# Performance work log

Measured on AMD Instinct MI355X. Metric: run time of the kernel, lower is better.

## Reference

```python
"""Two layers of a hybrid autoregressive decoder trunk with parallel gated token mixers.

Per layer (pre-RMSNorm everywhere, residual stream x of shape (BATCH, SEQ, D_MODEL)):
  x = x + 1/2 * SwiGLU_1(rmsnorm(x))                      (macaron first half)
  h = rmsnorm(x); one combined projection h @ w_in gives q/k/v of every head group of every
      mixer, the FoX forget-gate logits and the four per-channel branch-gate logits
  A: differential attention (4 heads, QK-norm, shared T5 relative bias)
  B: stick-breaking attention (6 heads, no softmax, no positional encoding, strictly causal)
  C: forgetting attention (6 heads, QK-norm, cumulative log-forget bias)
  D: dilated sliding-window attention, 3 head groups (window,dilation) = (128,1),(512,4),(2048,16),
     strided key gather, outputs of the groups merged by their softmax denominators (QK-norm, T5 bias)
  each branch -> D_MODEL via its own projection; merged = sum_i sigmoid(gate_i) * branch_i;
  x = x + merged @ w_out
  x = x + 1/2 * SwiGLU_2(rmsnorm(x))                      (macaron second half)
Inputs: x (BATCH, SEQ, D_MODEL) float32 plus parameters (leading DEPTH axis for per-layer ones,
rel_table (32, 10) shared by all layers). Output: (BATCH, SEQ, D_MODEL).
"""
import math
import jax, jax.numpy as jnp
from jax import lax
import numpy as np

D_MODEL = 1024
BATCH = 16
SEQ = 2048
DEPTH = 2

HEAD_DIM = 64
Q_BLOCK = 128
SCALE = HEAD_DIM ** -0.5
A_HEADS = 4
B_HEADS = 6
C_HEADS = 6
D_PAIRS = ((128, 1), (512, 4), (2048, 16))
D_GROUPS = len(D_PAIRS)
D_HEADS_PER_GROUP = 2
D_HEADS = D_GROUPS * D_HEADS_PER_GROUP
N_BRANCH = 4
FFN_HIDDEN = 2816
REL_BUCKETS = 32
REL_MAX_DIST = 128
REL_HEADS = A_HEADS + D_HEADS
RMS_EPS = 1e-6
NEG_INF = -1e30
IN_SPLITS = (
    A_HEADS * 2 * HEAD_DIM, A_HEADS * 2 * HEAD_DIM, A_HEADS * 2 * HEAD_DIM,
    B_HEADS * HEAD_DIM, B_HEADS * HEAD_DIM, B_HEADS * HEAD_DIM,
    C_HEADS * HEAD_DIM, C_HEADS * HEAD_DIM, C_HEADS * HEAD_DIM, C_HEADS,
    D_HEADS * HEAD_DIM, D_HEADS * HEAD_DIM, D_HEADS * HEAD_DIM,
    N_BRANCH * D_MODEL,
)
D_IN = sum(IN_SPLITS)
BRANCH_WIDTHS = (A_HEADS * 2 * HEAD_DIM, B_HEADS * HEAD_DIM, C_HEADS * HEAD_DIM, D_HEADS_PER_GROUP * HEAD_DIM)


def _offsets(sizes):
    return [int(v) for v in np.cumsum(sizes)[:-1]]


def rms_norm(x, g):
    xf = x.astype(jnp.float32)
    y = xf * lax.rsqrt(jnp.mean(xf * xf, axis=-1, keepdims=True) + RMS_EPS)
    return (y * g.astype(jnp.float32)).astype(x.dtype)


def swiglu(h, w_i, w_o):
    gate, up = jnp.split(h @ w_i, 2, axis=-1)
    return (jax.nn.silu(gate) * up) @ w_o


def split_heads(t, n):
    b, s, _ = t.shape
    return t.reshape(b, s, n, -1).transpose(0, 2, 1, 3)


def merge_heads(t):
    b, h, s, d = t.shape
    return t.transpose(0, 2, 1, 3).reshape(b, s, h * d)


def rel_bucket(n):
    max_exact = REL_BUCKETS // 2
    nf = jnp.maximum(n, 1).astype(jnp.float32)
    large = max_exact + (jnp.log(nf / max_exact) / math.log(REL_MAX_DIST / max_exact)
                         * (REL_BUCKETS - max_exact)).astype(jnp.int32)
    large = jnp.minimum(large, REL_BUCKETS - 1)
    return jnp.where(n < max_exact, n, large)


def causal_rel_bias(table, q0, kv_len):
    n = (q0 + jnp.arange(Q_BLOCK))[:, None] - jnp.arange(kv_len)[None, :]
    return jnp.moveaxis(table[rel_bucket(jnp.maximum(n, 0))], -1, 0).astype(jnp.float32)


def causal_mask(q0, kv_len, strict):
    t = (q0 + jnp.arange(Q_BLOCK))[:, None]
    s = jnp.arange(kv_len)[None, :]
    return s < t if strict else s <= t


def sweep_blocks(block_fn, seq):
    return jnp.concatenate([block_fn(i * Q_BLOCK, (i + 1) * Q_BLOCK) for i in range(seq // Q_BLOCK)], axis=2)


def diff_attention(q, k, v, q_gain, k_gain, lam_vecs, subln_gain, rel_table, lam_init):
    b, s, _ = q.shape
    q = rms_norm(q.reshape(b, s, A_HEADS, 2, HEAD_DIM), q_gain).transpose(0, 3, 2, 1, 4)
    k = rms_norm(k.reshape(b, s, A_HEADS, 2, HEAD_DIM), k_gain).transpose(0, 3, 2, 1, 4)
    v = split_heads(v, A_HEADS)
    lv = lam_vecs.astype(jnp.float32)
    lam = jnp.exp(jnp.sum(lv[0] * lv[1])) - jnp.exp(jnp.sum(lv[2] * lv[3])) + lam_init

    def block(q0, kv_len):
        sc = jnp.einsum('bmhqd,bmhkd->bmhqk', q[:, :, :, q0:q0 + Q_BLOCK], k[:, :, :, :kv_len],
                        preferred_element_type=jnp.float32) * SCALE + causal_rel_bias(rel_table, q0, kv_len)
        p = jax.nn.softmax(jnp.where(causal_mask(q0, kv_len, False), sc, NEG_INF), axis=-1)
        w = p[:, 0] - lam * p[:, 1]
        return jnp.einsum('bhqk,bhkd->bhqd', w.astype(v.dtype), v[:, :, :kv_len])

    o = sweep_blocks(block, s)
    o = rms_norm(o, subln_gain) * (1.0 - lam_init)
    return merge_heads(o)


def stick_breaking_attention(q, k, v):
    b, s, _ = q.shape
    q, k, v = split_heads(q, B_HEADS), split_heads(k, B_HEADS), split_heads(v, B_HEADS)

    def block(q0, kv_len):
        z = jnp.einsum('bhqd,bhkd->bhqk', q[:, :, q0:q0 + Q_BLOCK], k[:, :, :kv_len],
                       preferred_element_type=jnp.float32) * SCALE
        mask = causal_mask(q0, kv_len, True)
        u = jnp.where(mask, jax.nn.log_sigmoid(-z), 0.0)
        tail = lax.cumsum(u, axis=3, reverse=True) - u
        a = jnp.where(mask, jnp.exp(jax.nn.log_sigmoid(z) + tail), 0.0)
        return jnp.einsum('bhqk,bhkd->bhqd', a.astype(v.dtype), v[:, :, :kv_len])

    return merge_heads(sweep_blocks(block, s))


def forgetting_attention(q, k, v, f_logit, f_bias, q_gain, k_gain):
    b, s, _ = q.shape
    q = rms_norm(q.reshape(b, s, C_HEADS, HEAD_DIM), q_gain).transpose(0, 2, 1, 3)
    k = rms_norm(k.reshape(b, s, C_HEADS, HEAD_DIM), k_gain).transpose(0, 2, 1, 3)
    v = split_heads(v, C_HEADS)
    log_f = jax.nn.log_sigmoid((f_logit + f_bias).astype(jnp.float32))
    cum = jnp.cumsum(log_f, axis=1).transpose(0, 2, 1)

    def block(q0, kv_len):
        sc = jnp.einsum('bhqd,bhkd->bhqk', q[:, :, q0:q0 + Q_BLOCK], k[:, :, :kv_len],
                        preferred_element_type=jnp.float32) * SCALE
        sc = sc + cum[:, :, q0:q0 + Q_BLOCK, None] - cum[:, :, None, :kv_len]
        p = jax.nn.softmax(jnp.where(causal_mask(q0, kv_len, False), sc, NEG_INF), axis=-1)
        return jnp.einsum('bhqk,bhkd->bhqd', p.astype(v.dtype), v[:, :, :kv_len])

    return merge_heads(sweep_blocks(block, s))


def dilated_attention(q, k, v, q_gain, k_gain, rel_table):
    b, s, _ = q.shape
    shape5 = (b, s, D_GROUPS, D_HEADS_PER_GROUP, HEAD_DIM)
    q = rms_norm(q.reshape(shape5), q_gain)
    k = rms_norm(k.reshape(shape5), k_gain)
    v = v.reshape(shape5)
    outs, lses = [], []
    for g, (window, dilation) in enumerate(D_PAIRS):
        dist = dilation * jnp.arange(window // dilation + 1)
        bias = rel_table[rel_bucket(dist)][:, g * D_HEADS_PER_GROUP:(g + 1) * D_HEADS_PER_GROUP]
        bias = bias.T.astype(jnp.float32)
        qg, kg, vg = q[:, :, g], k[:, :, g], v[:, :, g]

        def block(q0):
            pos = q0 + jnp.arange(Q_BLOCK)[:, None] - dist[None, :]
            valid = pos >= 0
            idx = jnp.maximum(pos, 0)
            kb = jnp.take(kg, idx, axis=1)
            vb = jnp.take(vg, idx, axis=1)
            qb = lax.dynamic_slice_in_dim(qg, q0, Q_BLOCK, axis=1)
            sc = jnp.einsum('bqhd,bqkhd->bhqk', qb, kb, preferred_element_type=jnp.float32) * SCALE
            sc = jnp.where(valid, sc + bias[None, :, None, :], NEG_INF)
            m = jnp.max(sc, axis=-1, keepdims=True)
            e = jnp.exp(sc - m)
            l = jnp.sum(e, axis=-1, keepdims=True)
            o = jnp.einsum('bhqk,bqkhd->bqhd', (e / l).astype(vg.dtype), vb)
            lse = (m + jnp.log(l))[..., 0].transpose(0, 2, 1)
            return o, lse

        o, lse = lax.map(block, jnp.arange(s // Q_BLOCK) * Q_BLOCK)
        outs.append(o.transpose(1, 0, 2, 3, 4).reshape(b, s, D_HEADS_PER_GROUP, HEAD_DIM))
        lses.append(lse.transpose(1, 0, 2, 3).reshape(b, s, D_HEADS_PER_GROUP))
    alpha = jax.nn.softmax(jnp.stack(lses), axis=0)
    o = jnp.sum(alpha[..., None] * jnp.stack(outs).astype(jnp.float32), axis=0)
    return o.reshape(b, s, -1).astype(v.dtype)


def setup_inputs(seed: int = 0) -> dict:
    key = jax.random.key(seed)
    ks = iter(jax.random.split(key, 32))
    L, D = DEPTH, D_MODEL

    def nrm(shape, scale):
        return jax.random.normal(next(ks), shape, jnp.float32) * scale

    def gain(shape):
        return 1.0 + nrm(shape, 0.02)

    return {
        'x': nrm((BATCH, SEQ, D), 1.0),
        'rel_table': nrm((REL_BUCKETS, REL_HEADS), 0.2),
        'ffn1_norm': gain((L, D)),
        'ffn1_w_in': nrm((L, D, 2 * FFN_HIDDEN), D ** -0.5),
        'ffn1_w_out': nrm((L, FFN_HIDDEN, D), FFN_HIDDEN ** -0.5),
        'mix_norm': gain((L, D)),
        'w_in': nrm((L, D, D_IN), D ** -0.5),
        'gate_bias': nrm((L, N_BRANCH * D), 0.02),
        'forget_bias': 2.0 + nrm((L, C_HEADS), 0.1),
        'a_q_norm': gain((L, HEAD_DIM)),
        'a_k_norm': gain((L, HEAD_DIM)),
        'a_lambda': nrm((L, 4, HEAD_DIM), 0.1),
        'a_subln': gain((L, 2 * HEAD_DIM)),
        'c_q_norm': gain((L, HEAD_DIM)),
        'c_k_norm': gain((L, HEAD_DIM)),
        'd_q_norm': gain((L, HEAD_DIM)),
        'd_k_norm': gain((L, HEAD_DIM)),
        'w_branch': jnp.concatenate([nrm((L, w, D), w ** -0.5) for w in BRANCH_WIDTHS], axis=1),
        'w_out': nrm((L, D, D), D ** -0.5),
        'ffn2_norm': gain((L, D)),
        'ffn2_w_in': nrm((L, D, 2 * FFN_HIDDEN), D ** -0.5),
        'ffn2_w_out': nrm((L, FFN_HIDDEN, D), FFN_HIDDEN ** -0.5),
    }


def reference(x, rel_table, ffn1_norm, ffn1_w_in, ffn1_w_out, mix_norm, w_in, gate_bias, forget_bias,
              a_q_norm, a_k_norm, a_lambda, a_subln, c_q_norm, c_k_norm, d_q_norm, d_k_norm,
              w_branch, w_out, ffn2_norm, ffn2_w_in, ffn2_w_out):
    b, s, _ = x.shape
    in_idx = _offsets(IN_SPLITS)
    br_idx = _offsets(BRANCH_WIDTHS)
    for l in range(DEPTH):
        x = x + 0.5 * swiglu(rms_norm(x, ffn1_norm[l]), ffn1_w_in[l], ffn1_w_out[l])
        h = rms_norm(x, mix_norm[l])
        (aq, ak, av, bq, bk, bv, cq, ck, cv, cf, dq, dk, dv, gl) = jnp.split(h @ w_in[l], in_idx, axis=-1)
        lam_init = 0.8 - 0.6 * math.exp(-0.3 * l)
        oa = diff_attention(aq, ak, av, a_q_norm[l], a_k_norm[l], a_lambda[l], a_subln[l],
                            rel_table[:, :A_HEADS], lam_init)
        ob = stick_breaking_attention(bq, bk, bv)
        oc = forgetting_attention(cq, ck, cv, cf, forget_bias[l], c_q_norm[l], c_k_norm[l])
        od = dilated_attention(dq, dk, dv, d_q_norm[l], d_k_norm[l], rel_table[:, A_HEADS:])
        wa, wb, wc, wd = jnp.split(w_branch[l], br_idx, axis=0)
        gates = jax.nn.sigmoid(gl + gate_bias[l]).reshape(b, s, N_BRANCH, D_MODEL)
        merged = (gates[:, :, 0] * (oa @ wa) + gates[:, :, 1] * (ob @ wb)
                  + gates[:, :, 2] * (oc @ wc) + gates[:, :, 3] * (od @ wd))
        x = x + merged @ w_out[l]
        x = x + 0.5 * swiglu(rms_norm(x, ffn2_norm[l]), ffn2_w_in[l], ffn2_w_out[l])
    return x
```

## Files before the change

kernel.hip:

```cpp
#include <hip/hip_runtime.h>
#include <hip/hip_cooperative_groups.h>
#include <cstdio>
#include <cstdint>
#include <cmath>
namespace cg = cooperative_groups;
namespace pg8 {
#define PG8_LAS __attribute__((address_space(3)))
typedef unsigned short bf16_t;
typedef short bf16x8 __attribute__((ext_vector_type(8)));
typedef float f32x4 __attribute__((ext_vector_type(4)));
typedef unsigned u32x4 __attribute__((ext_vector_type(4)));
constexpr int BM = 256, BK = 64, HALF = 128, HTB = HALF * BK * 2  , STAGE_BYTES = 8 * HTB, NXCD = 8, WGM = 8;

__host__ __device__ __forceinline__ int lds_byte(int r, int c) { const int st = (r >> 4) * 2 + (c >> 5), rr = r & 15, cc = c & 31, ob = rr * 64 + cc * 2; return st * 1024 + (ob ^ (((ob >> 9) & 1) << 5)); }
__host__ __device__ __forceinline__ void stage_rc(int b, int& R, int& C) { const int st = b / 1024, sb = b % 1024, swz = sb ^ (((sb >> 9) & 1) << 5); R = (st >> 1) * 16 + swz / 64; C = (st & 1) * 32 + (swz % 64) / 2; }
__host__ __device__ __forceinline__ int perm32(int rho) { const int n = rho >> 4, i = rho & 15; return 8 * (i >> 2) + 4 * n + (i & 3); }

struct Unit { int pm, pn; };
struct Gemm { const bf16_t* A; const bf16_t* Bt; int M, N, K; };

struct StaticOrder {
    int nM, nN, nwg, G, c;
    __host__ __device__ void init(int M, int N, int G_, int c_) { nM = M / BM; nN = N / BM; nwg = nM * nN; G = G_; c = c_; }
    __host__ __device__ bool next(int i, Unit& u) const {
// ... 535 lines not shown
#pragma unroll
        for (int i = 0; i < 16; ++i) {
            const int j0 = k0 + (i & 3) + 8 * (i >> 2) + 4 * h, n0 = t - j0, n1 = n0 - 32;
            const float b0 = lut[min(max(n0, 0), 128)], b1 = lut[min(max(n1, 0), 128)];
            const bool v0 = (n0 >= 0) && (n0 <= W) && ((n0 & dmask) == 0), v1 = (n1 >= 0) && (n1 <= W) && ((n1 & dmask) == 0);
            s0[i] = v0 ? s0[i] + b0 : NINF; s1[i] = v1 ? s1[i] + b1 : NINF;
        }
    }
    float ps = 0.f;
#pragma unroll
    for (int i = 0; i < 16; ++i) { s0[i] = fexp2(s0[i]); s1[i] = fexp2(s1[i]); ps += s0[i] + s1[i]; }
    l += ps;
}

__device__ __forceinline__ void stick_block(f32x16& s, float& Rr, int t, int kbase, int h, bool diag) {
    float u[16], gs[4], pg[4];
#pragma unroll
    for (int i = 0; i < 16; ++i) {
        const float z = s[i];
        const float sp = fmaxf(z, 0.f) + flog2(1.0f + fexp2(-fabsf(z)));
        const int j = kbase + (i & 3) + 8 * (i >> 2) + 4 * h;
        const bool valid = !diag || (j < t);
        u[i] = valid ? -sp : 0.f;
        s[i] = valid ? (z - sp) : -__builtin_inff();
    }
#pragma unroll
    for (int c = 0; c < 4; ++c) { gs[c] = (u[4 * c] + u[4 * c + 1]) + (u[4 * c + 2] + u[4 * c + 3]); pg[c] = __shfl_xor(gs[c], 32); }
    float run = Rr;
#pragma unroll
    for (int c = 3; c >= 0; --c) {
        float tl = run + ((h == 0) ? pg[c] : 0.f);
#pragma unroll
        for (int jj = 3; jj >= 0; --jj) { const int i = 4 * c + jj; const float a = fexp2(s[i] + tl); tl += u[i]; s[i] = a; }
        run += gs[c] + pg[c];
    }
    Rr = run;
}

template <int KIND  , int DV>
__device__ __forceinline__ void attn_pass(LAS unsigned char* L, const bf16* Qp, int qpitch, const bf16* Kp, int kpitch, const bf16* Vp, int vpitch,
                                          int q0w, int t_lo, int t_hi, f32x16 (&o)[DV / 32], const float bnd, float& l, float& Rr,
                                          const LAS float* lut, const LAS float* cb, int W, int dmask, const int tid, const bool wave_on = true) {
    const int lane = tid & 63, r = lane & 31, h = lane >> 5;
    const int t = q0w + r, qlo = q0w, qhi = wave_on ? q0w + 31 : -1;
    bf16x8 qf[4];
#pragma unroll
    for (int ks = 0; ks < 4; ++ks) qf[ks] = *(const bf16x8*)(Qp + (unsigned)((wave_on ? t : 0) * qpitch + 16 * ks + 8 * h));
    TileRegs<DV> TA, TB;
    __syncthreads();
    tile_load<DV>(TA, Kp, kpitch, Vp, vpitch, t_hi * 64, tid);
    tile_store<DV>(TA, L + AL_KS0, L + AL_VT0, tid);
    if (t_hi - 1 >= t_lo) tile_load<DV>(TA, Kp, kpitch, Vp, vpitch, (t_hi - 1) * 64, tid);
    float rowshift = 0.f;
    if (KIND == 1) rowshift = -cb[t] - bnd;
    int buf = 0;
#define ATTN_STEP(TCUR, TNXT)                                                                                                          \
    {                                                                                                                                   \
        __syncthreads();                                                                                                                \
        if (tt - 2 >= t_lo) tile_load<DV>(TNXT, Kp, kpitch, Vp, vpitch, (tt - 2) * 64, tid);                                            \
        const int k0 = tt * 64;                                                                                                         \
        bool active = (k0 <= qhi);                                                                                                      \
        if (KIND == 2) active = active && (k0 + 63 >= qlo - W);                                                                         \
        if (active) {                                                                                                                   \
            LAS unsigned char* ks = L + (buf ? AL_KS1 : AL_KS0);                                                                        \
            LAS unsigned char* vt = L + (buf ? AL_VT1 : AL_VT0);                                                                        \
            f32x16 s0, s1;                                                                                                              \
            _Pragma("unroll") for (int i = 0; i < 16; ++i) { s0[i] = 0.f; s1[i] = 0.f; }                                                \
            _Pragma("unroll") for (int kk = 0; kk < 4; ++kk) {                                                                          \
                const bf16x8 a0 = *(const LAS bf16x8*)(ks + (r * KPITCH + 16 * kk + 8 * h) * 2);                                        \
                const bf16x8 a1 = *(const LAS bf16x8*)(ks + ((32 + r) * KPITCH + 16 * kk + 8 * h) * 2);                                 \
                s0 = MFMA32(a0, qf[kk], s0); s1 = MFMA32(a1, qf[kk], s1);                                                               \
            }                                                                                                                           \
            if (KIND == 3) {                                                                                                            \
                const bool diag = (k0 + 63 >= qlo);                                                                                     \
                stick_block(s1, Rr, t, k0 + 32, h, diag);                                                                               \
                stick_block(s0, Rr, t, k0, h, diag);                                                                                    \
            } else {                                                                                                                    \
                softmax_tile<KIND>(s0, s1, l, t, k0, h, qlo, lut, cb, W, dmask, rowshift);                                              \
            }                                                                                                                           \
            _Pragma("unroll") for (int st = 0; st < 2; ++st) {                                                                          \
                const bf16x8 pb = pack8(s0, st);                                                                                        \
                _Pragma("unroll") for (int db = 0; db < DV / 32; ++db) o[db] = MFMA32(vfrag<DV>(vt, 32 * db, 16 * st + 4 * h, lane), pb, o[db]);      \
            }                                                                                                                           \
            _Pragma("unroll") for (int st = 0; st < 2; ++st) {                                                                          \
                const bf16x8 pb = pack8(s1, st);                                                                                        \
                _Pragma("unroll") for (int db = 0; db < DV / 32; ++db) o[db] = MFMA32(vfrag<DV>(vt, 32 * db, 32 + 16 * st + 4 * h, lane), pb, o[db]); \
            }                                                                                                                           \
        }                                                                                                                               \
        if (tt - 1 >= t_lo) tile_store<DV>(TCUR, L + (buf ? AL_KS0 : AL_KS1), L + (buf ? AL_VT0 : AL_VT1), tid);                        \
        buf ^= 1;                                                                                                                       \
    }
    for (int tt = t_hi; tt >= t_lo; tt -= 2) {
        ATTN_STEP(TA, TB)
        if (tt - 1 < t_lo) break;
        { const int tt_save = tt; (void)tt_save; }
        tt -= 1;
        ATTN_STEP(TB, TA)
        tt += 1;
    }
#undef ATTN_STEP
}

__device__ __forceinline__ void qk_tile(LAS unsigned char* ks, const bf16x8 (&qf)[4], int r, int h, f32x16& s0, f32x16& s1) {
    bf16x8 kf[8];
#pragma unroll
    for (int kk = 0; kk < 4; ++kk) {
        kf[2 * kk]     = *(const LAS bf16x8*)(ks + (r * KPITCH + 16 * kk + 8 * h) * 2);
        kf[2 * kk + 1] = *(const LAS bf16x8*)(ks + ((32 + r) * KPITCH + 16 * kk + 8 * h) * 2);
    }
#pragma unroll
    for (int i = 0; i < 16; ++i) { s0[i] = 0.f; s1[i] = 0.f; }
#pragma unroll
    for (int kk = 0; kk < 4; ++kk) { s0 = MFMA32(kf[2 * kk], qf[kk], s0); s1 = MFMA32(kf[2 * kk + 1], qf[kk], s1); }
}
__device__ __forceinline__ void pv_tile(LAS unsigned char* vt, const f32x16& s0, const f32x16& s1, int h, int lane, f32x16 (&o)[2]) {
#pragma unroll
    for (int st = 0; st < 2; ++st) {
        const bf16x8 pb = pack8(s0, st);
#pragma unroll
        for (int db = 0; db < 2; ++db) o[db] = MFMA32(vfrag<64>(vt, 32 * db, 16 * st + 4 * h, lane), pb, o[db]);
    }
#pragma unroll
    for (int st = 0; st < 2; ++st) {
        const bf16x8 pb = pack8(s1, st);
#pragma unroll
        for (int db = 0; db < 2; ++db) o[db] = MFMA32(vfrag<64>(vt, 32 * db, 32 + 16 * st + 4 * h, lane), pb, o[db]);
    }
}
template <int KIND  >
__device__ __forceinline__ void score_tile(f32x16& s0, f32x16& s1, float& l, float& Rr, int t, int k0, int h, int qlo, const LAS float* lut, const LAS float* cb, int W, int dmask, float rowshift) {
    if (KIND == 3) { const bool diag = (k0 + 63 >= qlo); stick_block(s1, Rr, t, k0 + 32, h, diag); stick_block(s0, Rr, t, k0, h, diag); }
    else softmax_tile<KIND>(s0, s1, l, t, k0, h, qlo, lut, cb, W, dmask, rowshift);
}

template <int KIND  >
__device__ __forceinline__ void attn_pass2(LAS unsigned char* L, const bf16* Qp, int qpitch, const bf16* Kp, int kpitch, const bf16* Vp, int vpitch,
                                           int q0w, int t_lo, int t_hi, f32x16 (&o)[2], const float bnd, float& l, float& Rr,
                                           const LAS float* lut, const LAS float* cb, int W, int dmask, const int tid, const bool wave_on = true) {
    const int lane = tid & 63, r = lane & 31, h = lane >> 5;
    const int t = q0w + r, qlo = q0w, qhi = wave_on ? q0w + 31 : -1;
    bf16x8 qf[4];
#pragma unroll
    for (int ks = 0; ks < 4; ++ks) qf[ks] = *(const bf16x8*)(Qp + (unsigned)((wave_on ? t : 0) * qpitch + 16 * ks + 8 * h));
    TileRegs<64> TA, TB;
    __syncthreads();
    tile_load<64>(TA, Kp, kpitch, Vp, vpitch, t_hi * 64, tid);
    if (t_hi - 1 >= t_lo) tile_load<64>(TB, Kp, kpitch, Vp, vpitch, (t_hi - 1) * 64, tid);
    tile_store<64>(TA, L + 0, L + 36864, tid);
    if (t_hi - 1 >= t_lo) tile_store<64>(TB, L + 9216, L + 36864 + 9216, tid);
    if (t_hi - 2 >= t_lo) tile_load<64>(TA, Kp, kpitch, Vp, vpitch, (t_hi - 2) * 64, tid);
    if (t_hi - 3 >= t_lo) tile_load<64>(TB, Kp, kpitch, Vp, vpitch, (t_hi - 3) * 64, tid);
    float rowshift = 0.f;
    if (KIND == 1) rowshift = -cb[t] - bnd;
    int par = 0;
    for (int tt = t_hi; tt >= t_lo; tt -= 2) {
        __syncthreads();
        const int k0a = tt * 64, k0b = k0a - 64;
        bool actA = (k0a <= qhi), actB = (tt - 1 >= t_lo) && (k0b <= qhi);
        if (KIND == 2) { actA = actA && (k0a + 63 >= qlo - W); actB = actB && (k0b + 63 >= qlo - W); }
        LAS unsigned char* ksA = L + par * 9216;       LAS unsigned char* vtA = L + 36864 + par * 9216;
        LAS unsigned char* ksB = L + (par + 1) * 9216; LAS unsigned char* vtB = L + 36864 + (par + 1) * 9216;
        if (actA && actB) {
            f32x16 a0, a1, b0, b1;
            qk_tile(ksA, qf, r, h, a0, a1);
            qk_tile(ksB, qf, r, h, b0, b1);
            score_tile<KIND>(a0, a1, l, Rr, t, k0a, h, qlo, lut, cb, W, dmask, rowshift);
            pv_tile(vtA, a0, a1, h, lane, o);
            score_tile<KIND>(b0, b1, l, Rr, t, k0b, h, qlo, lut, cb, W, dmask, rowshift);
            pv_tile(vtB, b0, b1, h, lane, o);
        } else if (actA) {
            f32x16 a0, a1;
            qk_tile(ksA, qf, r, h, a0, a1);
            score_tile<KIND>(a0, a1, l, Rr, t, k0a, h, qlo, lut, cb, W, dmask, rowshift);
            pv_tile(vtA, a0, a1, h, lane, o);
        } else if (actB) {
            f32x16 b0, b1;
            qk_tile(ksB, qf, r, h, b0, b1);
            score_tile<KIND>(b0, b1, l, Rr, t, k0b, h, qlo, lut, cb, W, dmask, rowshift);
            pv_tile(vtB, b0, b1, h, lane, o);
        }
        const int np = par ^ 2;
        if (tt - 2 >= t_lo) tile_store<64>(TA, L + np * 9216, L + 36864 + np * 9216, tid);
        if (tt - 3 >= t_lo) tile_store<64>(TB, L + (np + 1) * 9216, L + 36864 + (np + 1) * 9216, tid);
        if (tt - 4 >= t_lo) tile_load<64>(TA, Kp, kpitch, Vp, vpitch, (tt - 4) * 64, tid);
        if (tt - 5 >= t_lo) tile_load<64>(TB, Kp, kpitch, Vp, vpitch, (tt - 5) * 64, tid);
        par = np;
    }
}

template <int NB> __device__ __forceinline__ void zero_o(f32x16 (&o)[NB]) {
#pragma unroll
    for (int b = 0; b < NB; ++b)
#pragma unroll
        for (int i = 0; i < 16; ++i) o[b][i] = 0.f;
}
__device__ __forceinline__ void store_o64(const f32x16 (&o)[2], float inv, bf16* orow, int h) {
#pragma unroll
    for (int db = 0; db < 2; ++db)
#pragma unroll
        for (int c = 0; c < 4; ++c) {
            v2u w; w.x = pk2(o[db][4 * c] * inv, o[db][4 * c + 1] * inv); w.y = pk2(o[db][4 * c + 2] * inv, o[db][4 * c + 3] * inv);
            *(v2u*)(orow + 32 * db + 8 * c + 4 * h) = w;
        }
}

constexpr int N_ABC_ITEMS = 8 * 256, N_ATT_ITEMS = N_ABC_ITEMS + 512;
constexpr size_t DP_O = 0, DP_L = (size_t)48 << 20;

__device__ __forceinline__ void attention_phase(PPtr p, int layer, LAS unsigned char* L, unsigned* counter, const bool do_store) {
    const int tid = opaque_tid(), lane = tid & 63, wave = tid >> 6, r = lane & 31, h = lane >> 5;
    unsigned char* big = p->ws + WS_BIG;
    LAS float* lut = (LAS float*)(L + AL_LUT);
    LAS float* cb = (LAS float*)(L + AL_CB);
    LAS float* scan = (LAS float*)(L + AL_SCAN);
    volatile LAS unsigned* itemw = (volatile LAS unsigned*)(L + AL_ITEM);
    const float* rel = p->in[1];
    for (;;) {
        __syncthreads();
        if (tid == 0) itemw[0] = atomicAdd(counter, 1u);
        __syncthreads();
        const int idx = (int)itemw[0];
        if (idx >= N_ATT_ITEMS) break;
        int tl_ = tid; asm volatile("" : "+v"(tl_));
        const int lane = tl_ & 63, r = lane & 31, h = lane >> 5;
        int qb, rr, dsel = 0;
        if (idx < N_ABC_ITEMS) { qb = 7 - (idx >> 8); rr = idx & 255; }
        else { dsel = idx - N_ABC_ITEMS; qb = 0; rr = 256; }
#ifdef PROBE_ATT_TYPE
        if (!do_store) { const int ty = (rr < 64) ? 0 : (rr < 160 ? 1 : (rr < 256 ? 2 : 3)); if (ty != PROBE_ATT_TYPE) continue; }
#endif
        const int q0blk = qb * 256, q0w = q0blk + 32 * wave;
        const int t_hi = (q0blk + 255) >> 6;
        float dummyR = 0.f;
        if (rr < 64) {
            const int b = rr >> 2, hd = rr & 3;
            float bnd;
            {
                float mq = fabsf(p->in[9][layer * 64 + lane]), mk = fabsf(p->in[10][layer * 64 + lane]), mb = (lane < 32) ? fabsf(rel[lane * 10 + hd]) : 0.f;
#pragma unroll
                for (int o_ = 1; o_ < 64; o_ <<= 1) { mq = fmaxf(mq, __shfl_xor(mq, o_)); mk = fmaxf(mk, __shfl_xor(mk, o_)); mb = fmaxf(mb, __shfl_xor(mb, o_)); }
                bnd = 64.f * mq * mk * QSCALE * 1.02f + mb * LOG2E + 0.5f;
            }
            if (tid <= 128) lut[tid] = rel[rel_bucket(tid) * 10 + hd] * LOG2E - bnd;
            const float* lv = p->in[11] + (size_t)layer * 256;
            const float lam = expf(wave_sum(lv[lane] * lv[64 + lane])) - expf(wave_sum(lv[128 + lane] * lv[192 + lane])) + p->lam_init[layer];
            const size_t rowb = (size_t)b * S;
            bf16* QA = (bf16*)(big + B_QA) + rowb * 512 + hd * 128;
            const bf16* KA = (const bf16*)(big + B_KA) + rowb * 512 + hd * 128;
            const bf16* VA = (const bf16*)(big + B_VA) + rowb * 512 + hd * 128;
            LAS unsigned* o0p = (LAS unsigned*)(L + AL_O0) + tid;
            f32x16 o[4]; float l;
            zero_o<4>(o); l = 0.f;
            attn_pass<0, 128>(L, QA, 512, KA, 512, VA, 512, q0w, 0, t_hi, o, bnd, l, dummyR, lut, cb, 0, 0, tid);
            { const float inv = 1.0f / (l + __shfl_xor(l, 32));
#pragma unroll
              for (int db = 0; db < 4; ++db)
#pragma unroll
                  for (int i = 0; i < 8; ++i) o0p[(db * 8 + i) * NTHREADS] = pk2(o[db][2 * i] * inv, o[db][2 * i + 1] * inv); }
            zero_o<4>(o); l = 0.f;
            attn_pass<0, 128>(L, QA + 64, 512, KA + 64, 512, VA, 512, q0w, 0, t_hi, o, bnd, l, dummyR, lut, cb, 0, 0, tid);
            { const float inv = lam / (l + __shfl_xor(l, 32));
              float ss = 0.f;
#pragma unroll
              for (int db = 0; db < 4; ++db)
#pragma unroll
                  for (int i = 0; i < 8; ++i) {
                      const unsigned w0 = o0p[(db * 8 + i) * NTHREADS];
                      const float a = bflo(w0) - o[db][2 * i] * inv, c = bfhi(w0) - o[db][2 * i + 1] * inv;
                      o[db][2 * i] = a; o[db][2 * i + 1] = c; ss += a * a + c * c;
                  }
              ss += __shfl_xor(ss, 32);
              const float rs = rsqrtf(ss * (1.0f / 128.0f) + RMS_EPS) * p->one_minus_lam_init[layer];
              const float* sg = p->in[12] + (size_t)layer * 128;
              bf16* orow = QA + (size_t)(q0w + r) * 512;
              if (do_store)
#pragma unroll
              for (int db = 0; db < 4; ++db)
#pragma unroll
                  for (int c = 0; c < 4; ++c) {
                      const int dv = 32 * db + 8 * c + 4 * h;
                      const f32x4 g4 = *(const f32x4*)(sg + dv);
                      v2u w; w.x = pk2(o[db][4 * c] * rs * g4[0], o[db][4 * c + 1] * rs * g4[1]); w.y = pk2(o[db][4 * c + 2] * rs * g4[2], o[db][4 * c + 3] * rs * g4[3]);
                      *(v2u*)(orow + dv) = w;
                  }
            }
        } else if (rr < 160) {
            const int q = rr - 64, b = q / 6, hd = q % 6;
            const size_t rowb = (size_t)b * S;
            bf16* QB = (bf16*)(big + B_QB) + rowb * 384 + hd * 64;
            const bf16* KB = (const bf16*)(big + B_KB) + rowb * 384 + hd * 64;
            const bf16* VB = (const bf16*)(big + B_VB) + rowb * 384 + hd * 64;
            f32x16 o[2]; float l = 0.f, Rr = 0.f;
            zero_o<2>(o);
            attn_pass2<3>(L, QB, 384, KB, 384, VB, 384, q0w, 0, t_hi, o, 0.f, l, Rr, lut, cb, 0, 0, tid);
            if (do_store) store_o64(o, 1.0f, QB + (size_t)(q0w + r) * 384, h);
        } else if (rr < 256) {
            const int q = rr - 160, b = q / 6, hd = q % 6;
            const size_t rowb = (size_t)b * S;
            {
                const int qend = q0blk + 256;
                const float* lf = (const float*)(p->ws + WS_LOGF) + rowb * 8 + hd;
                int tq = tid; asm volatile("" : "+v"(tq));
                float v[4];
#pragma unroll
                for (int i = 0; i < 4; ++i) { const int tok = 4 * tq + i; v[i] = (tok < qend) ? lf[(size_t)tok * 8] : 0.f; }
                v[1] += v[0]; v[2] += v[1]; v[3] += v[2];
                float incl = v[3];
#pragma unroll
                for (int off = 1; off < 64; off <<= 1) { const float y = __shfl_up(incl, off); if (lane >= off) incl += y; }
                if (lane == 63) scan[wave] = incl;
                __syncthreads();
                float pre = incl - v[3];
                for (int w2 = 0; w2 < wave; ++w2) pre += scan[w2];
#pragma unroll
                for (int i = 0; i < 4; ++i) cb[4 * tid + i] = -(pre + v[i]) * LOG2E;
            }
            bf16* QC = (bf16*)(big + B_QC) + rowb * 384 + hd * 64;
            const bf16* KC = (const bf16*)(big + B_KC) + rowb * 384 + hd * 64;
            const bf16* VC = (const bf16*)(big + B_VC) + rowb * 384 + hd * 64;
            float bnd;
            {   float mq = fabsf(p->in[13][layer * 64 + lane]), mk = fabsf(p->in[14][layer * 64 + lane]);
#pragma unroll
                for (int o_ = 1; o_ < 64; o_ <<= 1) { mq = fmaxf(mq, __shfl_xor(mq, o_)); mk = fmaxf(mk, __shfl_xor(mk, o_)); }
                bnd = 64.f * mq * mk * QSCALE * 1.02f + 0.5f; }
            f32x16 o[2]; float l = 0.f;
            zero_o<2>(o);
            attn_pass2<1>(L, QC, 384, KC, 384, VC, 384, q0w, 0, t_hi, o, bnd, l, dummyR, lut, cb, 0, 0, tid);
            const float inv = 1.0f / (l + __shfl_xor(l, 32));
            if (do_store) store_o64(o, inv, QC + (size_t)(q0w + r) * 384, h);
        } else {
            int g, dd, bh, rsel, npass;
            if (dsel < 256)      { g = 0; dd = 1;  bh = dsel & 31; rsel = 7 - (dsel >> 5); npass = 1; }
            else if (dsel < 384) { const int j = dsel - 256; g = 1; dd = 4;  bh = j & 31; rsel = j >> 5; npass = 2; }
            else                 { const int j = dsel - 384; g = 2; dd = 16; bh = j & 31; rsel = j >> 5; npass = 4; }
            const int b = bh >> 1, hs = bh & 1, Sv = S / dd;
            const size_t rowb = (size_t)b * S;
            float bnd;
            {   float mq = fabsf(p->in[15][layer * 64 + lane]), mk = fabsf(p->in[16][layer * 64 + lane]);
                float mb = (lane < 32) ? fmaxf(fmaxf(fabsf(rel[lane * 10 + 4 + hs]), fabsf(rel[lane * 10 + 6 + hs])), fabsf(rel[lane * 10 + 8 + hs])) : 0.f;
#pragma unroll
                for (int o_ = 1; o_ < 64; o_ <<= 1) { mq = fmaxf(mq, __shfl_xor(mq, o_)); mk = fmaxf(mk, __shfl_xor(mk, o_)); mb = fmaxf(mb, __shfl_xor(mb, o_)); }
                bnd = 64.f * mq * mk * QSCALE * 1.02f + mb * LOG2E + 0.5f; }
            if (tid <= 128) lut[tid] = rel[rel_bucket(min(dd * tid, 2047)) * 10 + 4 + 2 * g + hs] * LOG2E - bnd;
            const int col = (2 * g + hs) * 64;
#pragma unroll 1
            for (int pi = 0; pi < npass; ++pi) {
                const int rho = (g == 0) ? 0 : (g == 1 ? rsel : rsel + 4 * pi);
                const int q0v = (g == 0) ? rsel * 256 : (g == 1 ? (1 - pi) * 256 : 0);
                const bf16* QD = (const bf16*)(big + B_QD) + (rowb + rho) * 384 + col;
                const bf16* KD = (const bf16*)(big + B_KD) + (rowb + rho) * 384 + col;
                const bf16* VD = (const bf16*)(big + B_VD) + (rowb + rho) * 384 + col;
                const int q0wv = q0v + 32 * wave;
                const bool won = q0wv < Sv;
                const int thv = (min(q0v + 255, Sv - 1)) >> 6, tlv = max(0, q0v - 128) >> 6;
                f32x16 o[2]; float l = 0.f;
                zero_o<2>(o);
                attn_pass<2, 64>(L, QD, 384 * dd, KD, 384 * dd, VD, 384 * dd, q0wv, tlv, thv, o, bnd, l, dummyR, lut, cb, 128, 0, tid, won);
                const float lt = l + __shfl_xor(l, 32);
                if (won && do_store) {
                    const size_t tok = rowb + rho + (size_t)dd * (q0wv + r);
                    float* po = (float*)((unsigned char*)p->out + DP_O) + ((size_t)g * M + tok) * 128 + hs * 64;
#pragma unroll
                    for (int db = 0; db < 2; ++db)
#pragma unroll
                        for (int c = 0; c < 4; ++c) *(f32x4*)(po + 32 * db + 8 * c + 4 * h) = (f32x4){o[db][4 * c], o[db][4 * c + 1], o[db][4 * c + 2], o[db][4 * c + 3]};
                    if (h == 0) ((float*)((unsigned char*)p->out + DP_L))[((size_t)g * M + tok) * 2 + hs] = lt;
                }
            }
        }
    }
}

__device__ __forceinline__ void dcombine_phase(float* dout, bf16* od) {
    const int tid = opaque_tid();
    const float* PO = (const float*)((unsigned char*)dout + DP_O); const float* PL = (const float*)((unsigned char*)dout + DP_L);
    for (int u = blockIdx.x * NTHREADS + tid; u < M * 32; u += gridDim.x * NTHREADS) {
        const int tok = u >> 5, c0 = (u & 31) * 8;
        v4u w = {0u, 0u, 0u, 0u};
        if (c0 < 128) {
            const int hs = c0 >> 6;
            f32x4 a = {0.f, 0.f, 0.f, 0.f}, bq = a; float lsum = 0.f;
#pragma unroll
            for (int g = 0; g < 3; ++g) {
                const float* q = PO + ((size_t)g * M + tok) * 128 + c0;
                a = a + *(const f32x4*)q; bq = bq + *(const f32x4*)(q + 4);
                lsum += PL[((size_t)g * M + tok) * 2 + hs];
            }
            const float inv = 1.0f / lsum;
            w.x = pk2(a[0] * inv, a[1] * inv); w.y = pk2(a[2] * inv, a[3] * inv); w.z = pk2(bq[0] * inv, bq[1] * inv); w.w = pk2(bq[2] * inv, bq[3] * inv);
        }
        *(v4u*)(od + (size_t)tok * 256 + c0) = w;
    }
}

#define XB_TMO      128
#define XB_XCNT(j)  (256  + 64 * (j))
#define XB_XSUB(j)  (1280 + 64 * (j))
#define XB_XGEN(j)  (2304 + 64 * (j))
#define XB_TOP      3328
#define XB_TOPGEN   3392
#define XCD_BAR_WORDS 3456
#define XB_SPIN_CAP (1u << 18)

__device__ __forceinline__ unsigned xb_ld(unsigned* p)              { return __hip_atomic_load(p, __ATOMIC_RELAXED, __HIP_MEMORY_SCOPE_AGENT); }
__device__ __forceinline__ unsigned xb_add(unsigned* p, unsigned v) { return __hip_atomic_fetch_add(p, v, __ATOMIC_RELAXED, __HIP_MEMORY_SCOPE_AGENT); }
__device__ __forceinline__ unsigned xb_xcc_id() { return (unsigned)__builtin_amdgcn_s_getreg((3 << 11) | 20) & 0xFu; }
#define XB_SPIN(cond, bar) do { unsigned _sp = 0; while (cond) { __builtin_amdgcn_s_sleep(1); \
    if ((++_sp & 255u) == 0u) { if (xb_ld(&(bar)[XB_TMO])) break; if (_sp > XB_SPIN_CAP) { atomicAdd(&(bar)[XB_TMO], 1u); break; } } } } while (0)

struct XcdBarrier {
    unsigned* bar; unsigned x;
    volatile LAS unsigned* st;
};

__device__ __forceinline__ XcdBarrier xcd_barrier_post(unsigned* bar, volatile LAS unsigned* st) {
    XcdBarrier b; b.bar = bar; b.x = xb_xcc_id(); b.st = st;
    if (threadIdx.x == 0) (void)xb_add(&bar[XB_XCNT(b.x)], 1u);
    return b;
}
__device__ __forceinline__ void xcd_barrier_complete(unsigned* bar, unsigned x, unsigned& nloc, unsigned& nx) {
    const unsigned G = gridDim.x * gridDim.y * gridDim.z;
    unsigned sum, cnt, mine, sp = 0u;
    for (;;) {
        sum = 0u; cnt = 0u; mine = 0u;
#pragma unroll
        for (unsigned j = 0; j < 16; ++j) { const unsigned c = xb_ld(&bar[XB_XCNT(j)]); sum += c; cnt += (c > 0u) ? 1u : 0u; mine = (j == x) ? c : mine; }
        if (sum == G) break;
        __builtin_amdgcn_s_sleep(1);
        if ((++sp & 255u) == 0u) { if (xb_ld(&bar[XB_TMO])) break; if (sp > XB_SPIN_CAP) { atomicAdd(&bar[XB_TMO], 1u); break; } }
    }
    nloc = mine > 0u ? mine : 1u; nx = cnt > 0u ? cnt : 1u;
}

__device__ __forceinline__ void xcd_barrier(const XcdBarrier& b) {
    asm volatile("s_waitcnt vmcnt(0)" ::: "memory");
    __syncthreads();
    if (threadIdx.x == 0) {
        unsigned* bar = b.bar;
        __builtin_amdgcn_s_waitcnt(0);
        unsigned nloc = b.st[0], nx = b.st[1];
        if (nloc == 0u) { xcd_barrier_complete(bar, b.x, nloc, nx); b.st[0] = nloc; b.st[1] = nx; }
        const unsigned old = xb_add(&bar[XB_XSUB(b.x)], 1u);
        const unsigned gen = old / nloc;
        if (old + 1u == (gen + 1u) * nloc) {
            __builtin_amdgcn_fence(__ATOMIC_RELEASE, "agent");
            asm volatile("s_waitcnt vmcnt(0)" ::: "memory");
            const unsigned og = xb_add(&bar[XB_TOP], 1u);
            const unsigned tg = og / nx;
            if (og + 1u == (tg + 1u) * nx) xb_add(&bar[XB_TOPGEN], 1u);
            else XB_SPIN(xb_ld(&bar[XB_TOPGEN]) == tg, bar);
            __builtin_amdgcn_fence(__ATOMIC_ACQUIRE, "agent");
            xb_add(&bar[XB_XGEN(b.x)], 1u);
            asm volatile("s_waitcnt vmcnt(0)" ::: "memory");
        } else {
            XB_SPIN(xb_ld(&bar[XB_XGEN(b.x)]) == gen, bar);
            __builtin_amdgcn_fence(__ATOMIC_ACQUIRE, "agent");
            asm volatile("s_waitcnt vmcnt(0)" ::: "memory");
        }
    }
    __syncthreads();
}

struct EpiAny {
    static constexpr bool PERM = true, AFTER_DRAIN = false;
    PPtr pp; LAS unsigned char* lds; int kind, layer, bi; float* outf; float scale; const float* rss_in; float* rss_out;
    __device__ __forceinline__ void operator()(AccRef acc, const pg8::Unit& u, int wr, int wc, int fr, int fq) const {
        asm volatile("" : "+v"(fr), "+v"(fq));
        unsigned char* ws = pp->ws; unsigned char* big = ws + WS_BIG;
        LAS float* rst = (LAS float*)(lds + 131072 + 256);
        if (kind == 0 || kind == 2 || kind == 4) {
            const int t = opaque_tid();
            if (t < 256) rst[t] = row_rs(rss_in, u.pm * 256 + t);
            __syncthreads();
        }
        if (kind == 0) { EpiSwiglu E{(bf16*)big, rst}; E(acc, u, wr, wc, fr, fq); }
        else if (kind == 1) { EpiResid E{(bf16*)(ws + WS_HN), outf, scale, rss_out}; E(acc, u, wr, wc, fr, fq); }
        else if (kind == 2) {
            const int l = layer;
            EpiQKV E{big, pp->in[9] + l * 64, pp->in[10] + l * 64, pp->in[13] + l * 64, pp->in[14] + l * 64, pp->in[15] + l * 64, pp->in[16] + l * 64, pp->in[8] + l * 6, (float*)(ws + WS_LOGF), rst};
            E(acc, u, wr, wc, fr, fq);
        }
        else if (kind == 3) { EpiPStore E{(v4u*)(big + B_P)}; E(acc, u, wr, wc, fr, fq); }
        else { EpiGate E{pp->in[7] + (size_t)layer * 4 * D + (size_t)bi * D, (const v4u*)(big + B_P), (v4u*)(big + B_TMP), (bf16*)(big + B_MRG), bi == 0, bi == 3, rst}; E(acc, u, wr, wc, fr, fq); }
    }
};

constexpr int STEPS_PER_LAYER = 16, CW_BAR = 4096;
#ifndef PROBE_STEP
#define PROBE_STEP (-1)
#endif
#ifndef PROBE_SYNCS
#define PROBE_SYNCS 0
#endif
__global__ void __launch_bounds__(NTHREADS, 2) mega_fwd(Params p) {
    extern __shared__ __attribute__((aligned(16))) unsigned char lds_raw[];
    LAS unsigned char* lds = (LAS unsigned char*)lds_raw;
    cg::grid_group grid = cg::this_grid();

    if (blockIdx.x == 0) for (int i = threadIdx.x; i < CW_BAR + XCD_BAR_WORDS; i += NTHREADS) ((unsigned*)(p.ws + WS_CTL))[i] = 0u;
    volatile LAS unsigned* bst = (volatile LAS unsigned*)(lds + LDS_BST);
    if (threadIdx.x < 2) bst[threadIdx.x] = 0u;
    prologue_weights(p, lds);
#ifdef PROBE_PROLOGUE
    prologue_weights(p, lds);
#endif
    norm_phase(p.in[0], (bf16*)(p.ws + WS_HN), (float*)(p.ws + WS_RSP));
    grid.sync();
    (void)xcd_barrier_post((unsigned*)(p.ws + WS_CTL) + CW_BAR, bst);

    constexpr int SPL = STEPS_PER_LAYER + ((PROBE_STEP >= 0) ? 1 : 0);
#pragma unroll 1
    for (int step = 0; step < 2 * SPL; ++step) {
        const int l = step / SPL; int k = step % SPL; bool dry = false;
        if (PROBE_STEP >= 0) { if (k == PROBE_STEP) dry = true; else if (k > PROBE_STEP) k -= 1; }
        PPtr pp = (PPtr)__builtin_amdgcn_kernarg_segment_ptr(); asm volatile("" : "+s"(pp));
        unsigned char* ws = pp->ws;
        unsigned char* wb = ws + WS_W + (size_t)l * W_LAYER;
        unsigned char* big = ws + WS_BIG;
        bf16* HN = (bf16*)(ws + WS_HN);
        float* xres = pp->out;
// ... 67 lines not shown
```

Measured before the change: 4.994 ms.

## Skip negligible attention tiles via forget-bias and stick-breaking cutoffs; split dilated items

Forgetting attention now skips key tiles whose cumulative log-forget bias falls below a threshold, both by raising the lower tile bound and by per-tile checks. Stick-breaking attention ends its backward scan early once every wave's remaining log-mass is below a threshold, coordinated through LDS flags. Dilated attention work items are no longer looped over passes inside one item; each pass becomes its own item, doubling the dilated item count to improve load balance. The early exits rely on contributions under the threshold being numerically negligible and add a few extra barriers and flag checks.

After: 4.717 ms. 5.5% less time.

```diff
diff --git a/kernel.hip b/kernel.hip
--- a/kernel.hip
+++ b/kernel.hip
@@ -711,12 +711,24 @@
     if (t_hi - 3 >= t_lo) tile_load<64>(TB, Kp, kpitch, Vp, vpitch, (t_hi - 3) * 64, tid);
     float rowshift = 0.f;
     if (KIND == 1) rowshift = -cb[t] - bnd;
+    volatile LAS int* dflag = (volatile LAS int*)(L + AL_ITEM + 32);
+    const int wv = tid >> 6;
+    if (KIND == 3 && lane == 0) { dflag[wv] = 0; dflag[8 + wv] = 0; }
+    bool wdone = false; int it = 0;
     int par = 0;
-    for (int tt = t_hi; tt >= t_lo; tt -= 2) {
+    for (int tt = t_hi; tt >= t_lo; tt -= 2, ++it) {
         __syncthreads();
+        if (KIND == 3) {
+            const int rb = ((it + 1) & 1) * 8;
+            const int alld = dflag[rb] & dflag[rb + 1] & dflag[rb + 2] & dflag[rb + 3] & dflag[rb + 4] & dflag[rb + 5] & dflag[rb + 6] & dflag[rb + 7];
+            if (alld) break;
+        }
         const int k0a = tt * 64, k0b = k0a - 64;
         bool actA = (k0a <= qhi), actB = (tt - 1 >= t_lo) && (k0b <= qhi);
         if (KIND == 2) { actA = actA && (k0a + 63 >= qlo - W); actB = actB && (k0b + 63 >= qlo - W); }
+        if (KIND == 3) { actA = actA && !wdone; actB = actB && !wdone; }
+        if (KIND == 1) {
+            actA = actA && (cb[k0a + 63] - cb[qlo] >= -152.0f); actB = actB && (k0b >= 0) && (cb[max(k0b, 0) + 63] - cb[qlo] >= -152.0f); }
         LAS unsigned char* ksA = L + par * 9216;       LAS unsigned char* vtA = L + 36864 + par * 9216;
         LAS unsigned char* ksB = L + (par + 1) * 9216; LAS unsigned char* vtB = L + 36864 + (par + 1) * 9216;
         if (actA && actB) {
@@ -738,6 +750,10 @@
             score_tile<KIND>(b0, b1, l, Rr, t, k0b, h, qlo, lut, cb, W, dmask, rowshift);
             pv_tile(vtB, b0, b1, h, lane, o);
         }
+        if (KIND == 3) {
+            wdone = wdone || (wave_on ? (__all(Rr < -152.0f) != 0) : true);
+            if (lane == 0) dflag[(it & 1) * 8 + wv] = wdone ? 1 : 0;
+        }
         const int np = par ^ 2;
         if (tt - 2 >= t_lo) tile_store<64>(TA, L + np * 9216, L + 36864 + np * 9216, tid);
         if (tt - 3 >= t_lo) tile_store<64>(TB, L + (np + 1) * 9216, L + 36864 + (np + 1) * 9216, tid);
@@ -763,7 +779,7 @@
         }
 }
 
-constexpr int N_ABC_ITEMS = 8 * 256, N_ATT_ITEMS = N_ABC_ITEMS + 512;
+constexpr int N_ABC_ITEMS = 8 * 256, N_ATT_ITEMS = N_ABC_ITEMS + 1024;
 constexpr size_t DP_O = 0, DP_L = (size_t)48 << 20;
 
 __device__ __forceinline__ void attention_phase(PPtr p, int layer, LAS unsigned char* L, unsigned* counter, const bool do_store) {
@@ -884,14 +900,17 @@
                 bnd = 64.f * mq * mk * QSCALE * 1.02f + 0.5f; }
             f32x16 o[2]; float l = 0.f;
             zero_o<2>(o);
-            attn_pass2<1>(L, QC, 384, KC, 384, VC, 384, q0w, 0, t_hi, o, bnd, l, dummyR, lut, cb, 0, 0, tid);
+            __syncthreads();
+            int tlc = 0;
+            while (tlc < t_hi && (cb[64 * tlc + 63] - cb[q0blk] < -152.0f)) ++tlc;
+            attn_pass2<1>(L, QC, 384, KC, 384, VC, 384, q0w, tlc, t_hi, o, bnd, l, dummyR, lut, cb, 0, 0, tid);
             const float inv = 1.0f / (l + __shfl_xor(l, 32));
             if (do_store) store_o64(o, inv, QC + (size_t)(q0w + r) * 384, h);
         } else {
-            int g, dd, bh, rsel, npass;
-            if (dsel < 256)      { g = 0; dd = 1;  bh = dsel & 31; rsel = 7 - (dsel >> 5); npass = 1; }
-            else if (dsel < 384) { const int j = dsel - 256; g = 1; dd = 4;  bh = j & 31; rsel = j >> 5; npass = 2; }
-            else                 { const int j = dsel - 384; g = 2; dd = 16; bh = j & 31; rsel = j >> 5; npass = 4; }
+            int g, dd, rho, q0v, bh;
+            if (dsel < 256)      { g = 0; dd = 1;  bh = dsel & 31; rho = 0; q0v = (7 - (dsel >> 5)) * 256; }
+            else if (dsel < 512) { const int j = dsel - 256; g = 1; dd = 4; bh = j & 31; rho = (j >> 5) & 3; q0v = (1 - (j >> 7)) * 256; }
+            else                 { const int j = dsel - 512; g = 2; dd = 16; bh = j & 31; rho = j >> 5; q0v = 0; }
             const int b = bh >> 1, hs = bh & 1, Sv = S / dd;
             const size_t rowb = (size_t)b * S;
             float bnd;
@@ -902,29 +921,24 @@
                 bnd = 64.f * mq * mk * QSCALE * 1.02f + mb * LOG2E + 0.5f; }
             if (tid <= 128) lut[tid] = rel[rel_bucket(min(dd * tid, 2047)) * 10 + 4 + 2 * g + hs] * LOG2E - bnd;
             const int col = (2 * g + hs) * 64;
-#pragma unroll 1
-            for (int pi = 0; pi < npass; ++pi) {
-                const int rho = (g == 0) ? 0 : (g == 1 ? rsel : rsel + 4 * pi);
-                const int q0v = (g == 0) ? rsel * 256 : (g == 1 ? (1 - pi) * 256 : 0);
-                const bf16* QD = (const bf16*)(big + B_QD) + (rowb + rho) * 384 + col;
-                const bf16* KD = (const bf16*)(big + B_KD) + (rowb + rho) * 384 + col;
-                const bf16* VD = (const bf16*)(big + B_VD) + (rowb + rho) * 384 + col;
-                const int q0wv = q0v + 32 * wave;
-                const bool won = q0wv < Sv;
-                const int thv = (min(q0v + 255, Sv - 1)) >> 6, tlv = max(0, q0v - 128) >> 6;
-                f32x16 o[2]; float l = 0.f;
-                zero_o<2>(o);
-                attn_pass<2, 64>(L, QD, 384 * dd, KD, 384 * dd, VD, 384 * dd, q0wv, tlv, thv, o, bnd, l, dummyR, lut, cb, 128, 0, tid, won);
-                const float lt = l + __shfl_xor(l, 32);
-                if (won && do_store) {
-                    const size_t tok = rowb + rho + (size_t)dd * (q0wv + r);
-                    float* po = (float*)((unsigned char*)p->out + DP_O) + ((size_t)g * M + tok) * 128 + hs * 64;
-#pragma unroll
-                    for (int db = 0; db < 2; ++db)
-#pragma unroll
-                        for (int c = 0; c < 4; ++c) *(f32x4*)(po + 32 * db + 8 * c + 4 * h) = (f32x4){o[db][4 * c], o[db][4 * c + 1], o[db][4 * c + 2], o[db][4 * c + 3]};
-                    if (h == 0) ((float*)((unsigned char*)p->out + DP_L))[((size_t)g * M + tok) * 2 + hs] = lt;
-                }
+            const bf16* QD = (const bf16*)(big + B_QD) + (rowb + rho) * 384 + col;
+            const bf16* KD = (const bf16*)(big + B_KD) + (rowb + rho) * 384 + col;
+            const bf16* VD = (const bf16*)(big + B_VD) + (rowb + rho) * 384 + col;
+            const int q0wv = q0v + 32 * wave;
+            const bool won = q0wv < Sv;
+            const int thv = (min(q0v + 255, Sv - 1)) >> 6, tlv = max(0, q0v - 128) >> 6;
+            f32x16 o[2]; float l = 0.f;
+            zero_o<2>(o);
+            attn_pass<2, 64>(L, QD, 384 * dd, KD, 384 * dd, VD, 384 * dd, q0wv, tlv, thv, o, bnd, l, dummyR, lut, cb, 128, 0, tid, won);
+            const float lt = l + __shfl_xor(l, 32);
+            if (won && do_store) {
+                const size_t tok = rowb + rho + (size_t)dd * (q0wv + r);
+                float* po = (float*)((unsigned char*)p->out + DP_O) + ((size_t)g * M + tok) * 128 + hs * 64;
+#pragma unroll
+                for (int db = 0; db < 2; ++db)
+#pragma unroll
+                    for (int c = 0; c < 4; ++c) *(f32x4*)(po + 32 * db + 8 * c + 4 * h) = (f32x4){o[db][4 * c], o[db][4 * c + 1], o[db][4 * c + 2], o[db][4 * c + 3]};
+                if (h == 0) ((float*)((unsigned char*)p->out + DP_L))[((size_t)g * M + tok) * 2 + hs] = lt;
             }
         }
     }
```
